# Kernel tuning notes

Hardware: AMD Instinct MI355X
Metric: run time of the kernel (lower is better)

## Reference

```python
import jax, jax.numpy as jnp
from jax import lax

D_MODEL = 1024
BATCH = 4
SEQ = 4096
DEPTH = 2
DEC_BATCH = 128
DEC_SEQ = 8
PAST_LEN = 16384

N_MIXERS = 2
N_ATTN_LAYERS = (DEPTH + 1) // 2
N_RET_LAYERS = DEPTH // 2
PLE_DIM = 256
ROPE_THETA = 10000.0
NORM_EPS = 1e-6
NEG_INF = -1e30
WINDOW = 128
ATTN_HEADS = 16
ATTN_KV_HEADS = 4
ATTN_HEAD_DIM = 64
ATTN_GROUP = ATTN_HEADS // ATTN_KV_HEADS
ATTN_Q_DIM = ATTN_HEADS * ATTN_HEAD_DIM
ATTN_KV_DIM = ATTN_KV_HEADS * ATTN_HEAD_DIM
ATTN_IN_DIM = 2 * ATTN_Q_DIM + 2 * ATTN_KV_DIM
RET_HEADS = 4
RET_QK_DIM = D_MODEL // RET_HEADS
RET_V_DIM = 2 * RET_QK_DIM
RET_VW = RET_HEADS * RET_V_DIM
RET_IN_DIM = 2 * D_MODEL + 2 * RET_VW
RET_CHUNK = 128


def rms_norm(x, g):
    xf = x.astype(jnp.float32)
    y = xf * lax.rsqrt(jnp.mean(xf * xf, axis=-1, keepdims=True) + NORM_EPS)
    return (y * g.astype(jnp.float32)).astype(x.dtype)


def rope(x, pos):
    half = x.shape[-1] // 2
    inv = ROPE_THETA ** (-jnp.arange(half, dtype=jnp.float32) / half)
    ang = pos.astype(jnp.float32)[:, None] * inv[None, :]
    cos = jnp.cos(ang)[None, :, None, :]
    sin = jnp.sin(ang)[None, :, None, :]
    xf = x.astype(jnp.float32)
    x1, x2 = xf[..., :half], xf[..., half:]
    return jnp.concatenate([x1 * cos - x2 * sin, x2 * cos + x1 * sin], axis=-1).astype(x.dtype)


def sink_softmax(s, sink, mask):
    s = jnp.where(mask, s, NEG_INF)
    m = jnp.maximum(jnp.max(s, axis=-1, keepdims=True), sink)
    p = jnp.exp(s - m)
    return p / (jnp.sum(p, axis=-1, keepdims=True) + jnp.exp(sink - m))


def swa_project(h, w_in, pos):
    B, T, _ = h.shape
    z = h @ w_in
    q, k, v, g = jnp.split(z, [ATTN_Q_DIM, ATTN_Q_DIM + ATTN_KV_DIM, ATTN_Q_DIM + 2 * ATTN_KV_DIM], axis=-1)
    q = rope(q.reshape(B, T, ATTN_HEADS, ATTN_HEAD_DIM), pos)
    k = rope(k.reshape(B, T, ATTN_KV_HEADS, ATTN_HEAD_DIM), pos)
    v = v.reshape(B, T, ATTN_KV_HEADS, ATTN_HEAD_DIM)
    return q, k, v, g


def swa_prompt(h, w_in, sinks, w_out):
    B, T, _ = h.shape
    nb = T // WINDOW
    q, k, v, g = swa_project(h, w_in, jnp.arange(T))
    qb = q.reshape(B, nb, WINDOW, ATTN_KV_HEADS, ATTN_GROUP, ATTN_HEAD_DIM)
    kb = k.reshape(B, nb, WINDOW, ATTN_KV_HEADS, ATTN_HEAD_DIM)
    vb = v.reshape(B, nb, WINDOW, ATTN_KV_HEADS, ATTN_HEAD_DIM)
    kp = jnp.concatenate([jnp.zeros_like(kb[:, :1]), kb], axis=1)
    vp = jnp.concatenate([jnp.zeros_like(vb[:, :1]), vb], axis=1)
    k_band = jnp.concatenate([kp[:, :-1], kp[:, 1:]], axis=2)
    v_band = jnp.concatenate([vp[:, :-1], vp[:, 1:]], axis=2)
    s = jnp.einsum('bnqkgd,bnskd->bnkgqs', qb, k_band, preferred_element_type=jnp.float32) * (ATTN_HEAD_DIM ** -0.5)
    qi = jnp.arange(WINDOW)[:, None] + WINDOW
    kj = jnp.arange(2 * WINDOW)[None, :]
    diff = qi - kj
    band = (diff >= 0) & (diff < WINDOW)
    not_before_start = (jnp.arange(nb)[:, None, None] > 0) | (kj[None] >= WINDOW)
    mask = (band[None] & not_before_start)[None, :, None, None]
    sink = sinks.astype(jnp.float32).reshape(ATTN_KV_HEADS, ATTN_GROUP, 1, 1)
    p = sink_softmax(s, sink, mask).astype(v.dtype)
    o = jnp.einsum('bnkgqs,bnskd->bnqkgd', p, v_band).reshape(B, T, ATTN_Q_DIM)
    y = (o * jax.nn.silu(g)) @ w_out
    return y, k[:, T - WINDOW:], v[:, T - WINDOW:]


def swa_sample(h, k_buf, v_buf, w_in, sinks, w_out):
    B, L, _ = h.shape
    pos = PAST_LEN + jnp.arange(L)
    q, k, v, g = swa_project(h, w_in, pos)
    kc = jnp.concatenate([k_buf, k], axis=1)
    vc = jnp.concatenate([v_buf, v], axis=1)
    kpos = jnp.concatenate([PAST_LEN - WINDOW + jnp.arange(WINDOW), pos])
    diff = pos[:, None] - kpos[None, :]
    mask = ((diff >= 0) & (diff < WINDOW))[None, None, None]
    qg = q.reshape(B, L, ATTN_KV_HEADS, ATTN_GROUP, ATTN_HEAD_DIM)
    s = jnp.einsum('bqkgd,bskd->bkgqs', qg, kc, preferred_element_type=jnp.float32) * (ATTN_HEAD_DIM ** -0.5)
    sink = sinks.astype(jnp.float32).reshape(ATTN_KV_HEADS, ATTN_GROUP, 1, 1)
    p = sink_softmax(s, sink, mask).astype(vc.dtype)
    o = jnp.einsum('bkgqs,bskd->bqkgd', p, vc).reshape(B, L, ATTN_Q_DIM)
    y = (o * jax.nn.silu(g)) @ w_out
    return y, kc[:, -WINDOW:], vc[:, -WINDOW:]


def ret_log_gamma():
    return jnp.log1p(-(2.0 ** (-5.0 - jnp.arange(RET_HEADS, dtype=jnp.float32))))


def ret_project(h, w_in, pos):
    B, T, _ = h.shape
    z = h @ w_in
    q, k, v, g = jnp.split(z, [D_MODEL, 2 * D_MODEL, 2 * D_MODEL + RET_VW], axis=-1)
    q = rope(q.reshape(B, T, RET_HEADS, RET_QK_DIM), pos)
    k = rope(k.reshape(B, T, RET_HEADS, RET_QK_DIM), pos) * (RET_QK_DIM ** -0.5)
    v = v.reshape(B, T, RET_HEADS, RET_V_DIM)
    return q, k, v, g


def retention_chunk(state, q, k, v, lg):
    L = q.shape[1]
    q = q.astype(jnp.float32)
    k = k.astype(jnp.float32)
    v = v.astype(jnp.float32)
    idx = jnp.arange(L, dtype=jnp.float32)
    diff = idx[:, None] - idx[None, :]
    dmask = jnp.where(diff[None] >= 0, jnp.exp(jnp.maximum(diff, 0.0)[None] * lg[:, None, None]), 0.0)
    a = jnp.einsum('bqhd,bshd->bhqs', q, k) * dmask[None]
    inner = jnp.einsum('bhqs,bshe->bqhe', a, v)
    cross = jnp.einsum('bqhd,bhde->bqhe', q, state) * jnp.exp((idx + 1.0)[:, None] * lg[None])[None, :, :, None]
    k_dec = k * jnp.exp((L - 1.0 - idx)[:, None] * lg[None])[None, :, :, None]
    new_state = jnp.exp(L * lg)[None, :, None, None] * state + jnp.einsum('bshd,bshe->bhde', k_dec, v)
    return new_state, inner + cross


def ret_output(o, g, w_out, dtype):
    B, T = o.shape[0], o.shape[1]
    mu = jnp.mean(o, axis=-1, keepdims=True)
    var = jnp.mean(jnp.square(o - mu), axis=-1, keepdims=True)
    on = ((o - mu) * lax.rsqrt(var + NORM_EPS)).reshape(B, T, RET_VW).astype(dtype)
    return (on * jax.nn.silu(g)) @ w_out


def ret_prompt(h, w_in, w_out):
    B, T, _ = h.shape
    nc = T // RET_CHUNK
    q, k, v, g = ret_project(h, w_in, jnp.arange(T))
    lg = ret_log_gamma()
    to_chunks = lambda a: jnp.moveaxis(a.reshape(B, nc, RET_CHUNK, a.shape[2], a.shape[3]), 1, 0)

    def step(state, qkv):
        qc, kc, vc = qkv
        return retention_chunk(state, qc, kc, vc, lg)

    state0 = jnp.zeros((B, RET_HEADS, RET_QK_DIM, RET_V_DIM), jnp.float32)
    state, o = lax.scan(step, state0, (to_chunks(q), to_chunks(k), to_chunks(v)))
    o = jnp.moveaxis(o, 0, 1).reshape(B, T, RET_HEADS, RET_V_DIM)
    return ret_output(o, g, w_out, h.dtype), state


def ret_sample(h, state, w_in, w_out):
    L = h.shape[1]
    q, k, v, g = ret_project(h, w_in, PAST_LEN + jnp.arange(L))
    new_state, o = retention_chunk(state.astype(jnp.float32), q, k, v, ret_log_gamma())
    return ret_output(o, g, w_out, h.dtype), new_state.astype(state.dtype)


def residual_update(x, y, p, g_post, w_ple, w_gate):
    x = x + rms_norm(y, g_post)
    return x + jax.nn.sigmoid(x @ w_gate) * (p @ w_ple)


def setup_inputs(seed: int = 0) -> dict:
    key = jax.random.key(seed)
    ks = jax.random.split(key, 18)
    f32 = jnp.float32
    nrm = lambda k, shape, scale: jax.random.normal(k, shape, f32) * scale
    return {
        'x_prompt': nrm(ks[0], (BATCH, SEQ, D_MODEL), 1.0),
        'x_sample': nrm(ks[1], (DEC_BATCH, DEC_SEQ, D_MODEL), 1.0),
        'cache_k_win': nrm(ks[2], (N_ATTN_LAYERS, DEC_BATCH, WINDOW, ATTN_KV_HEADS, ATTN_HEAD_DIM), 1.0),
        'cache_v_win': nrm(ks[3], (N_ATTN_LAYERS, DEC_BATCH, WINDOW, ATTN_KV_HEADS, ATTN_HEAD_DIM), 1.0),
        'state_ret': nrm(ks[4], (N_RET_LAYERS, DEC_BATCH, RET_HEADS, RET_QK_DIM, RET_V_DIM), 0.1),
        'p_prompt': nrm(ks[5], (DEPTH, BATCH, SEQ, PLE_DIM), 1.0),
        'p_sample': nrm(ks[6], (DEPTH, DEC_BATCH, DEC_SEQ, PLE_DIM), 1.0),
        'pre_norm': 1.0 + nrm(ks[7], (DEPTH, D_MODEL), 0.1),
        'post_norm': 1.0 + nrm(ks[8], (DEPTH, D_MODEL), 0.1),
        'w_in_attn': nrm(ks[9], (N_ATTN_LAYERS, D_MODEL, ATTN_IN_DIM), D_MODEL ** -0.5),
        'attn_sinks': nrm(ks[10], (N_ATTN_LAYERS, ATTN_HEADS), 0.5),
        'w_out_attn': nrm(ks[11], (N_ATTN_LAYERS, ATTN_Q_DIM, D_MODEL), ATTN_Q_DIM ** -0.5),
        'w_in_ret': nrm(ks[12], (N_RET_LAYERS, D_MODEL, RET_IN_DIM), D_MODEL ** -0.5),
        'w_out_ret': nrm(ks[13], (N_RET_LAYERS, RET_VW, D_MODEL), RET_VW ** -0.5),
        'w_ple': nrm(ks[14], (DEPTH, PLE_DIM, D_MODEL), PLE_DIM ** -0.5),
        'w_ple_gate': nrm(ks[15], (DEPTH, D_MODEL, D_MODEL), D_MODEL ** -0.5),
    }


def reference(x_prompt, x_sample, cache_k_win, cache_v_win, state_ret, p_prompt, p_sample,
              pre_norm, post_norm, w_in_attn, attn_sinks, w_out_attn, w_in_ret, w_out_ret,
              w_ple, w_ple_gate):
    xp, xs = x_prompt, x_sample
    kwp, vwp, kws, vws, srp, srs = [], [], [], [], [], []
    for i in range(DEPTH):
        j = i // N_MIXERS
        hp = rms_norm(xp, pre_norm[i])
        hs = rms_norm(xs, pre_norm[i])
        if i % N_MIXERS == 0:
            yp, kp, vp = swa_prompt(hp, w_in_attn[j], attn_sinks[j], w_out_attn[j])
            ys, kn, vn = swa_sample(hs, cache_k_win[j], cache_v_win[j], w_in_attn[j], attn_sinks[j], w_out_attn[j])
            kwp.append(kp); vwp.append(vp); kws.append(kn); vws.append(vn)
        else:
            yp, sp = ret_prompt(hp, w_in_ret[j], w_out_ret[j])
            ys, sn = ret_sample(hs, state_ret[j], w_in_ret[j], w_out_ret[j])
            srp.append(sp.astype(state_ret.dtype)); srs.append(sn)
        xp = residual_update(xp, yp, p_prompt[i], post_norm[i], w_ple[i], w_ple_gate[i])
        xs = residual_update(xs, ys, p_sample[i], post_norm[i], w_ple[i], w_ple_gate[i])
    k_win_prompt = jnp.stack(kwp)
    v_win_prompt = jnp.stack(vwp)
    k_win_sample = jnp.stack(kws)
    v_win_sample = jnp.stack(vws)
    ret_state_prompt = jnp.stack(srp)
    ret_state_sample = jnp.stack(srs)
    return (xp, xs, k_win_prompt, v_win_prompt, k_win_sample, v_win_sample, ret_state_prompt, ret_state_sample)
```

## Files before the change

kernel.hip:

```cpp
#include <hip/hip_runtime.h>
#include <hip/hip_cooperative_groups.h>
#include <cstdio>
#include <cstdint>
namespace cg = cooperative_groups;

#define LAS __attribute__((address_space(3)))
typedef unsigned short bf16_t;
typedef short bf16x8 __attribute__((ext_vector_type(8)));
typedef float f32x4 __attribute__((ext_vector_type(4)));
typedef float f32x2 __attribute__((ext_vector_type(2)));
typedef unsigned u32x2 __attribute__((ext_vector_type(2)));
typedef unsigned u32x4 __attribute__((ext_vector_type(4)));

constexpr int MP = 16384, MS = 1024, MT = MP + MS;
constexpr int NT = 512;
#define REP_P0 1
#define REP_GIN 1
#define REP_ATT 1
#define REP_RA 1
#define REP_SYNC 0
#define REP_R3 1
#define REP_SCAN 1
#define REP_ROW 1
#define REP_GN1 1
// ... 450 lines not shown
        ss = wave_sum(ss);
        const float rr = rsqrtf(ss * (1.f / 1024.f) + EPS);
#pragma unroll
        for (int hh = 0; hh < 2; ++hh) { const int c = hh * 512 + lane * 8; const f32x4 g0 = *(const f32x4*)(g + c), g1 = *(const f32x4*)(g + c + 4); u32x4 o;
            o.x = cvt_pk_bf16(v[hh * 8 + 0] * rr * g0[0], v[hh * 8 + 1] * rr * g0[1]); o.y = cvt_pk_bf16(v[hh * 8 + 2] * rr * g0[2], v[hh * 8 + 3] * rr * g0[3]);
            o.z = cvt_pk_bf16(v[hh * 8 + 4] * rr * g1[0], v[hh * 8 + 5] * rr * g1[1]); o.w = cvt_pk_bf16(v[hh * 8 + 6] * rr * g1[2], v[hh * 8 + 7] * rr * g1[3]);
            *(u32x4*)(H + (size_t)row * 1024 + c) = o; }
    }
}
template <bool XB16>
__device__ __forceinline__ void resid_rows(const float* __restrict__ Xa, const float* __restrict__ Xb, const bf16_t* __restrict__ Xh, const bf16_t* __restrict__ Y, const float* __restrict__ g, bf16_t* __restrict__ H, int G) {
    const int tid_o = otid(), wave = tid_o >> 6, lane = tid_o & 63;
    for (int row = blockIdx.x * 8 + wave; row < MT; row += G * 8) {
        const bf16_t* y = Y + (size_t)row * 1024;
        f32x4 v[4]; float ss = 0.f;
#pragma unroll
        for (int i = 0; i < 4; ++i) { const u32x2 yw = *(const u32x2*)(y + lane * 4 + 256 * i); v[i] = (f32x4){bflo(yw.x), bfhi(yw.x), bflo(yw.y), bfhi(yw.y)}; ss += v[i][0] * v[i][0] + v[i][1] * v[i][1] + v[i][2] * v[i][2] + v[i][3] * v[i][3]; }
        ss = wave_sum(ss);
        const float rr = rsqrtf(ss * (1.f / 1024.f) + EPS);
#pragma unroll
        for (int i = 0; i < 4; ++i) { const int c = lane * 4 + 256 * i; const f32x4 gg = *(const f32x4*)(g + c); f32x4 xx;
            if (XB16) { const u32x2 xw = *(const u32x2*)(Xh + (size_t)row * 1024 + c); xx = (f32x4){bflo(xw.x), bfhi(xw.x), bflo(xw.y), bfhi(xw.y)}; }
            else xx = *(const f32x4*)((row < MP ? Xa + (size_t)row * 1024 : Xb + (size_t)(row - MP) * 1024) + c);
            *(u32x2*)(H + (size_t)row * 1024 + c) = pk4(xx + v[i] * rr * gg); }
    }
}

struct SkF32 { float* C; __device__ __forceinline__ void operator()(int row, int col, f32x4 v) const { *(f32x4*)(C + (size_t)row * 1024 + col) = v; } };
struct SkB16 { bf16_t* C; __device__ __forceinline__ void operator()(int row, int col, f32x4 v) const { *(u32x2*)(C + (size_t)row * 1024 + col) = pk4(v); } };
template <bool OB16> struct SkGate { const bf16_t* X1; const bf16_t* PLE; float* O; bf16_t* Ob;
    __device__ __forceinline__ void operator()(int row, int col, f32x4 a) const { const size_t o = (size_t)row * 1024 + col; const u32x2 xw = *(const u32x2*)(X1 + o), pw = *(const u32x2*)(PLE + o);
        const f32x4 x1 = {bflo(xw.x), bfhi(xw.x), bflo(xw.y), bfhi(xw.y)}, pl = {bflo(pw.x), bfhi(pw.x), bflo(pw.y), bfhi(pw.y)}; f32x4 r;
#pragma unroll
        for (int j = 0; j < 4; ++j) r[j] = x1[j] + sigmoid_f(a[j]) * pl[j];
        if (OB16) *(u32x2*)(Ob + o) = pk4(r); else *(f32x4*)(O + o) = r; } };
template <class Epi>
__device__ __forceinline__ void skinny_gemm(LAS unsigned char* lds, const bf16_t* __restrict__ A, const bf16_t* __restrict__ Bt, int K, const Epi& E, int G) {
    LAS float* red = (LAS float*)lds;
    const int tid = otid(), w = tid >> 6, lane = tid & 63, l16 = lane & 15, g = lane >> 4;
    const int KS = K >> 3, nks = KS >> 5;
    for (int u = blockIdx.x; u < 256; u += G) {
        const int row0 = (u >> 4) * 64, col0 = (u & 15) * 64;
        const bf16_t* ap = A + (size_t)(row0 + l16) * K + w * KS + 8 * g;
        const bf16_t* bp = Bt + (size_t)(col0 + l16) * K + w * KS + 8 * g;
        f32x4 acc[4][4];
#pragma unroll
        for (int mt = 0; mt < 4; ++mt)
#pragma unroll
            for (int nt = 0; nt < 4; ++nt) acc[mt][nt] = (f32x4){0.f, 0.f, 0.f, 0.f};
#pragma unroll 4
        for (int ks = 0; ks < nks; ++ks) {
            bf16x8 af[4], bf[4];
#pragma unroll
            for (int t = 0; t < 4; ++t) { af[t] = *(const bf16x8*)(ap + (size_t)(16 * t) * K + 32 * ks); bf[t] = *(const bf16x8*)(bp + (size_t)(16 * t) * K + 32 * ks); }
#pragma unroll
            for (int mt = 0; mt < 4; ++mt)
#pragma unroll
                for (int nt = 0; nt < 4; ++nt) acc[mt][nt] = __builtin_amdgcn_mfma_f32_16x16x32_bf16(bf[nt], af[mt], acc[mt][nt], 0, 0, 0);
        }
        __syncthreads();
#pragma unroll
        for (int mt = 0; mt < 4; ++mt)
#pragma unroll
            for (int nt = 0; nt < 4; ++nt) *(LAS f32x4*)(red + (w * 64 + 16 * mt + l16) * 68 + 16 * nt + 4 * g) = acc[mt][nt];
        __syncthreads();
#pragma unroll
        for (int j = 0; j < 2; ++j) { const int q = tid + 512 * j, row = q >> 4, c4 = (q & 15) * 4; f32x4 sum = *(const LAS f32x4*)(red + row * 68 + c4);
#pragma unroll
            for (int ww = 1; ww < 8; ++ww) sum += *(const LAS f32x4*)(red + (ww * 64 + row) * 68 + c4);
            E(row0 + row, col0 + c4, sum); }
    }
}

__device__ __forceinline__ void attn_prompt(LAS unsigned char* lds, const bf16_t* __restrict__ Zq, const bf16_t* __restrict__ Zk, const bf16_t* __restrict__ Zg, const bf16_t* __restrict__ vTp,
                                            const float* __restrict__ sinks, bf16_t* __restrict__ OG, int G) {
    LAS bf16_t* Ks = (LAS bf16_t*)lds;
    LAS bf16_t* Vt = (LAS bf16_t*)(lds + 256 * 72 * 2);
    const int tid = otid(), w = tid >> 6, lane = tid & 63, l16 = lane & 15, g = lane >> 4;
    for (int it = blockIdx.x; it < 512; it += G) {
        const int kvh = it & 3, nb = (it >> 2) & 31, b = it >> 7;
        __syncthreads();
#pragma unroll
        for (int i = 0; i < 4; ++i) { const int ch = tid + 512 * i, s = ch >> 3, c8 = ch & 7, t = (nb - 1) * 128 + s;
            u32x4 val = {0u, 0u, 0u, 0u}; if (t >= 0) val = *(const u32x4*)(Zk + (size_t)(b * 4096 + t) * 256 + kvh * 64 + c8 * 8);
            *(LAS u32x4*)(Ks + s * 72 + c8 * 8) = val; }
#pragma unroll
        for (int i = 0; i < 4; ++i) { const int ch = tid + 512 * i, d = ch >> 5, s0 = (ch & 31) * 8, t0 = (nb - 1) * 128 + s0;
            u32x4 val = {0u, 0u, 0u, 0u}; if (t0 >= 0) val = *(const u32x4*)(vTp + ((size_t)((b * 4 + kvh) * 64 + d)) * 4096 + t0);
            *(LAS u32x4*)(Vt + d * 264 + s0) = val; }
        __syncthreads();
        const int head = kvh * 4 + (w >> 1);
        const float sk = sinks[head];
        for (int qi = 0; qi < 4; ++qi) {
            const int qt = (w & 1) * 4 + qi;
            const size_t tq = (size_t)b * 4096 + nb * 128 + qt * 16 + l16;
            bf16x8 qf[2];
#pragma unroll
            for (int ks = 0; ks < 2; ++ks) qf[ks] = *(const bf16x8*)(Zq + tq * 1024 + head * 64 + ks * 32 + g * 8);
            f32x4 sa[9];
#pragma unroll
            for (int j = 0; j < 9; ++j) { sa[j] = (f32x4){0.f, 0.f, 0.f, 0.f};
#pragma unroll
                for (int ks = 0; ks < 2; ++ks) { const bf16x8 kf = *(const LAS bf16x8*)(Ks + (16 * (qt + j) + l16) * 72 + ks * 32 + g * 8);
                    sa[j] = __builtin_amdgcn_mfma_f32_16x16x32_bf16(kf, qf[ks], sa[j], 0, 0, 0); } }
            float mx = sk;
#pragma unroll
            for (int j = 0; j < 9; ++j)
#pragma unroll
                for (int r = 0; r < 4; ++r) {
                    bool vis = true;
                    if (j == 0) vis = (4 * g + r) > l16;
                    if (j == 8) vis = (4 * g + r) <= l16;
                    if (nb == 0 && (qt + j) < 8) vis = false;
                    sa[j][r] = vis ? sa[j][r] : -1e30f;
                    mx = fmaxf(mx, sa[j][r]);
                }
            mx = fmaxf(mx, __shfl_xor(mx, 16, 64)); mx = fmaxf(mx, __shfl_xor(mx, 32, 64));
            float sum = 0.f;
#pragma unroll
            for (int j = 0; j < 9; ++j)
#pragma unroll
                for (int r = 0; r < 4; ++r) { const float p = __expf(sa[j][r] - mx); sa[j][r] = p; sum += p; }
            sum += __shfl_xor(sum, 16, 64); sum += __shfl_xor(sum, 32, 64);
            const float inv = 1.f / (sum + __expf(sk - mx));
            f32x4 oa[4];
#pragma unroll
            for (int dt = 0; dt < 4; ++dt) oa[dt] = (f32x4){0.f, 0.f, 0.f, 0.f};
#pragma unroll
            for (int u = 0; u < 5; ++u) {
                u32x4 pw; pw.x = cvt_pk_bf16(sa[2 * u][0], sa[2 * u][1]); pw.y = cvt_pk_bf16(sa[2 * u][2], sa[2 * u][3]);
                if (u < 4) { pw.z = cvt_pk_bf16(sa[2 * u + 1][0], sa[2 * u + 1][1]); pw.w = cvt_pk_bf16(sa[2 * u + 1][2], sa[2 * u + 1][3]); } else { pw.z = 0u; pw.w = 0u; }
                const bf16x8 pf = __builtin_bit_cast(bf16x8, pw);
                const int k0 = 16 * (qt + 2 * u) + 4 * g, k1 = (u < 4) ? k0 + 16 : k0;
#pragma unroll
                for (int dt = 0; dt < 4; ++dt) {
                    const u32x2 v0 = *(const LAS u32x2*)(Vt + (16 * dt + l16) * 264 + k0), v1 = *(const LAS u32x2*)(Vt + (16 * dt + l16) * 264 + k1);
                    u32x4 vw; vw.x = v0.x; vw.y = v0.y; vw.z = v1.x; vw.w = v1.y;
                    oa[dt] = __builtin_amdgcn_mfma_f32_16x16x32_bf16(__builtin_bit_cast(bf16x8, vw), pf, oa[dt], 0, 0, 0);
                }
            }
#pragma unroll
            for (int dt = 0; dt < 4; ++dt) {
                const size_t o = tq * 1024 + head * 64 + 16 * dt + 4 * g;
                const u32x2 gw = *(const u32x2*)(Zg + o);
                f32x4 r; r[0] = oa[dt][0] * inv * bflo(gw.x); r[1] = oa[dt][1] * inv * bfhi(gw.x); r[2] = oa[dt][2] * inv * bflo(gw.y); r[3] = oa[dt][3] * inv * bfhi(gw.y);
                *(u32x2*)(OG + o) = pk4(r);
            }
        }
    }
}

__device__ __forceinline__ void attn_sample(LAS unsigned char* lds, const Params& P, const bf16_t* __restrict__ Zq, const bf16_t* __restrict__ Zk, const bf16_t* __restrict__ Zg, const bf16_t* __restrict__ vTs,
                                            bf16_t* __restrict__ OG, int G) {
    LAS float* Kc = (LAS float*)lds;
    LAS float* Vc = Kc + 136 * 68;
    LAS float* Qs = Vc + 136 * 68;
    LAS float* Sc = Qs + 32 * 68;
    const int tid = otid();
    for (int it = blockIdx.x; it < 512; it += G) {
        const int bs = it >> 2, kvh = it & 3;
        __syncthreads();
#pragma unroll
        for (int i = 0; i < 4; ++i) { const int ch = tid + 512 * i, j = ch >> 4, d4 = (ch & 15) * 4;
            const size_t src = ((size_t)(bs * 128 + j) * 4 + kvh) * 64 + d4;
            const f32x4 kv = *(const f32x4*)(P.cache_k + src), vv = *(const f32x4*)(P.cache_v + src);
            *(LAS f32x4*)(Kc + j * 68 + d4) = kv; *(LAS f32x4*)(Vc + j * 68 + d4) = vv;
            if (j >= 8) { const size_t dst = ((size_t)(bs * 128 + j - 8) * 4 + kvh) * 64 + d4; *(f32x4*)(P.out + OFF_KWS + dst) = kv; *(f32x4*)(P.out + OFF_VWS + dst) = vv; } }
        { const int l = tid >> 6, d = tid & 63;
          Kc[(128 + l) * 68 + d] = bf2f(Zk[(size_t)(MP + bs * 8 + l) * 256 + kvh * 64 + d]);
          Vc[(128 + l) * 68 + d] = bf2f(vTs[((size_t)((bs * 4 + kvh) * 64 + d)) * 8 + l]); }
#pragma unroll
        for (int i = 0; i < 4; ++i) { const int e = tid + 512 * i, rr = e >> 6, d = e & 63, hq = rr >> 3, l = rr & 7;
            Qs[rr * 68 + d] = bf2f(Zq[(size_t)(MP + bs * 8 + l) * 1024 + (kvh * 4 + hq) * 64 + d]); }
        __syncthreads();
        const int rr = tid >> 4, kl = tid & 15, l = rr & 7, hq = rr >> 3, head = kvh * 4 + hq;
        const float sk = P.sinks[head];
        float mx = sk;
#pragma unroll 1
        for (int m = 0; m < 9; ++m) {
            const int key = kl + 16 * m;
            if (key < 136) {
                float dot = -1e30f;
                const bool vis = key < 128 ? (key > l) : ((key - 128) <= l);
                if (vis) { float a = 0.f;
#pragma unroll
                    for (int d4 = 0; d4 < 16; ++d4) { const f32x4 q = *(const LAS f32x4*)(Qs + rr * 68 + d4 * 4), k = *(const LAS f32x4*)(Kc + key * 68 + d4 * 4); a += q[0] * k[0] + q[1] * k[1] + q[2] * k[2] + q[3] * k[3]; }
                    dot = a; }
                Sc[rr * 140 + key] = dot; mx = fmaxf(mx, dot);
            }
        }
#pragma unroll
        for (int o = 1; o < 16; o <<= 1) mx = fmaxf(mx, __shfl_xor(mx, o, 64));
        float sum = 0.f;
#pragma unroll 1
        for (int m = 0; m < 9; ++m) { const int key = kl + 16 * m;
            if (key < 136) { const float sv = Sc[rr * 140 + key]; const float p = sv > -1e29f ? __expf(sv - mx) : 0.f; sum += p; Sc[rr * 140 + key] = p; } }
#pragma unroll
        for (int o = 1; o < 16; o <<= 1) sum += __shfl_xor(sum, o, 64);
        const float inv = 1.f / (sum + __expf(sk - mx));
        __syncthreads();
        f32x4 o = {0.f, 0.f, 0.f, 0.f};
        for (int key = 0; key < 136; ++key) { const float p = Sc[rr * 140 + key]; const f32x4 v = *(const LAS f32x4*)(Vc + key * 68 + kl * 4); o += v * p; }
        const size_t oo = (size_t)(MP + bs * 8 + l) * 1024 + head * 64 + kl * 4;
        const u32x2 gw = *(const u32x2*)(Zg + oo);
        f32x4 r; r[0] = o[0] * inv * bflo(gw.x); r[1] = o[1] * inv * bfhi(gw.x); r[2] = o[2] * inv * bflo(gw.y); r[3] = o[3] * inv * bfhi(gw.y);
        *(u32x2*)(OG + oo) = pk4(r);
    }
}

__device__ __forceinline__ void ret_A(LAS unsigned char* lds, const bf16_t* __restrict__ Zq, const bf16_t* __restrict__ Zk, bf16_t* __restrict__ ABUF, bf16_t* __restrict__ KDT, int G) {
    LAS bf16_t* Qs = (LAS bf16_t*)lds;
    LAS bf16_t* Ks = (LAS bf16_t*)(lds + 128 * 264 * 2);
    const int tid = otid(), w = tid >> 6, lane = tid & 63, l16 = lane & 15, g = lane >> 4;
    for (int it = blockIdx.x; it < 512; it += G) {
        const int c = it & 31, h = (it >> 5) & 3, b = it >> 7;
        const float lg = ret_lg(h);
        const size_t tok0 = (size_t)b * 4096 + c * 128;
        __syncthreads();
#pragma unroll
        for (int i = 0; i < 8; ++i) { const int ch = tid + 512 * i, s = ch >> 5, c8 = (ch & 31) * 8; const size_t src = (tok0 + s) * 1024 + h * 256 + c8;
            *(LAS u32x4*)(Qs + s * 264 + c8) = *(const u32x4*)(Zq + src); *(LAS u32x4*)(Ks + s * 264 + c8) = *(const u32x4*)(Zk + src); }
        __syncthreads();
        const int i_row = 16 * w + l16;
#pragma unroll
        for (int nt = 0; nt < 8; ++nt) {
            f32x4 a = {0.f, 0.f, 0.f, 0.f};
            if (nt <= w) {
#pragma unroll
                for (int ks = 0; ks < 8; ++ks) { const bf16x8 kf = *(const LAS bf16x8*)(Ks + (16 * nt + l16) * 264 + ks * 32 + g * 8), qf = *(const LAS bf16x8*)(Qs + i_row * 264 + ks * 32 + g * 8);
                    a = __builtin_amdgcn_mfma_f32_16x16x32_bf16(kf, qf, a, 0, 0, 0); }
#pragma unroll
                for (int r = 0; r < 4; ++r) { const int s = 16 * nt + 4 * g + r; a[r] = (s <= i_row) ? a[r] * __expf((float)(i_row - s) * lg) : 0.f; }
            }
            *(u32x2*)(ABUF + ((size_t)it * 128 + i_row) * 128 + 16 * nt + 4 * g) = pk4(a);
        }
        { const int d = tid & 255, sg0 = tid >> 8;
#pragma unroll
          for (int k = 0; k < 8; ++k) { const int s0 = 8 * (sg0 + 2 * k); float v[8];
#pragma unroll
              for (int jj = 0; jj < 8; ++jj) v[jj] = bf2f(Ks[(s0 + jj) * 264 + d]) * __expf((float)(127 - s0 - jj) * lg);
              u32x4 wv; wv.x = cvt_pk_bf16(v[0], v[1]); wv.y = cvt_pk_bf16(v[2], v[3]); wv.z = cvt_pk_bf16(v[4], v[5]); wv.w = cvt_pk_bf16(v[6], v[7]);
              *(u32x4*)(KDT + ((size_t)it * 256 + d) * 128 + s0) = wv; } }
    }
}

__device__ __forceinline__ void ret_scan_unit(LAS unsigned char* lds, int u, const bf16_t* __restrict__ vTp, const bf16_t* __restrict__ KDT, bf16_t* __restrict__ SC, float* __restrict__ out) {
    LAS bf16_t* VT = (LAS bf16_t*)lds;
    const int tid = otid(), w = tid >> 6, lane = tid & 63, l16 = lane & 15, g = lane >> 4;
    const int xcd = u & 7, jj = u >> 3, bh = xcd * 2 + (jj >> 3), es = jj & 7, h = bh & 3;
    const float lg = ret_lg(h), g128 = __expf(128.f * lg);
    __syncthreads();
    const bf16_t* vrow = vTp + ((size_t)bh * 512 + es * 64 + (tid >> 3)) * 4096 + (tid & 7) * 16;
    LAS bf16_t* vdst = VT + (tid >> 3) * 136 + (tid & 7) * 16;
    { const u32x4 a = *(const u32x4*)vrow, bq = *(const u32x4*)(vrow + 8); *(LAS u32x4*)vdst = a; *(LAS u32x4*)(vdst + 8) = bq; }
    f32x4 sacc[2][4];
#pragma unroll
    for (int dt = 0; dt < 2; ++dt)
#pragma unroll
        for (int et = 0; et < 4; ++et) sacc[dt][et] = (f32x4){0.f, 0.f, 0.f, 0.f};
    const bf16_t* kptr = KDT + ((size_t)bh * 32 * 256 + 32 * w + l16) * 128 + 8 * g;
    bf16_t* scp = SC + (((size_t)bh * 32) * 512 + es * 64 + l16) * 256 + 32 * w + 4 * g;
    bf16x8 kf[2][4], kn[2][4];
#pragma unroll
    for (int dt = 0; dt < 2; ++dt)
#pragma unroll
        for (int ks = 0; ks < 4; ++ks) { kf[dt][ks] = *(const bf16x8*)(kptr + dt * 2048 + 32 * ks); kn[dt][ks] = kf[dt][ks]; }
    __syncthreads();
    for (int c = 0; c < 32; ++c) {
        const int buf = c & 1;
        u32x4 nv0 = {0u, 0u, 0u, 0u}, nv1 = {0u, 0u, 0u, 0u};
        if (c < 31) { nv0 = *(const u32x4*)(vrow + (c + 1) * 128); nv1 = *(const u32x4*)(vrow + (c + 1) * 128 + 8);
#pragma unroll
            for (int dt = 0; dt < 2; ++dt)
#pragma unroll
                for (int ks = 0; ks < 4; ++ks) kn[dt][ks] = *(const bf16x8*)(kptr + (size_t)(c + 1) * 256 * 128 + dt * 2048 + 32 * ks); }
        asm volatile("" ::: "memory");
        const LAS bf16_t* VTb = VT + buf * 64 * 136;
#pragma unroll
        for (int dt = 0; dt < 2; ++dt)
#pragma unroll
            for (int et = 0; et < 4; ++et) sacc[dt][et] *= g128;
#pragma unroll
        for (int et = 0; et < 4; ++et)
#pragma unroll
            for (int ks = 0; ks < 4; ++ks) { const bf16x8 vf = *(const LAS bf16x8*)(VTb + (16 * et + l16) * 136 + 32 * ks + 8 * g);
#pragma unroll
                for (int dt = 0; dt < 2; ++dt) sacc[dt][et] = __builtin_amdgcn_mfma_f32_16x16x32_bf16(kf[dt][ks], vf, sacc[dt][et], 0, 0, 0); }
        if (c < 31) {
#pragma unroll
            for (int dt = 0; dt < 2; ++dt)
#pragma unroll
                for (int et = 0; et < 4; ++et) *(u32x2*)(scp + (size_t)(c + 1) * 512 * 256 + (size_t)(16 * et) * 256 + 16 * dt) = pk4(sacc[dt][et]);
            LAS bf16_t* d2 = vdst + (buf ^ 1) * 64 * 136; *(LAS u32x4*)d2 = nv0; *(LAS u32x4*)(d2 + 8) = nv1;
        }
        lds_barrier();
#pragma unroll
        for (int dt = 0; dt < 2; ++dt)
#pragma unroll
            for (int ks = 0; ks < 4; ++ks) kf[dt][ks] = kn[dt][ks];
    }
#pragma unroll
    for (int dt = 0; dt < 2; ++dt)
#pragma unroll
        for (int et = 0; et < 4; ++et)
#pragma unroll
            for (int r = 0; r < 4; ++r) out[OFF_RSP + ((size_t)bh * 256 + 32 * w + 16 * dt + 4 * g + r) * 512 + es * 64 + 16 * et + l16] = sacc[dt][et][r];
}

__device__ __forceinline__ void ret_out_items(LAS unsigned char* lds, const bf16_t* __restrict__ Zq, const bf16_t* __restrict__ vTp, const bf16_t* __restrict__ ABUF, const bf16_t* __restrict__ SC, bf16_t* __restrict__ ORET, int G) {
    LAS bf16_t* VS = (LAS bf16_t*)lds;
    LAS bf16_t* SS = (LAS bf16_t*)(lds + 2 * 64 * 136 * 2);
    for (int it = blockIdx.x; it < 512; it += G) {
        const int tid = otid(), w = tid >> 6, lane = tid & 63, l16 = lane & 15, g = lane >> 4;
        const int bh = it >> 5, c = it & 31, b = bh >> 2, h = bh & 3;
        const float lg = ret_lg(h), gi = __expf((float)(16 * w + l16 + 1) * lg);
        bf16x8 af[4], qf[8];
        { const bf16_t* aptr = ABUF + (((size_t)bh * 32 + c) * 128 + 16 * w + l16) * 128 + 8 * g;
          const bf16_t* qptr = Zq + ((size_t)b * 4096 + c * 128 + 16 * w + l16) * 1024 + h * 256 + 8 * g;
#pragma unroll
          for (int ks = 0; ks < 4; ++ks) af[ks] = *(const bf16x8*)(aptr + 32 * ks);
#pragma unroll
          for (int kd = 0; kd < 8; ++kd) qf[kd] = *(const bf16x8*)(qptr + 32 * kd); }
        const bf16_t* vsrc = vTp + ((size_t)bh * 512 + (tid >> 4)) * 4096 + c * 128 + (tid & 15) * 8;
        const bf16_t* ssrc = SC + (((size_t)bh * 32 + c) * 512 + (tid >> 5)) * 256 + (tid & 31) * 8;
        LAS bf16_t* vd = VS + (tid >> 4) * 136 + (tid & 15) * 8; LAS bf16_t* sd = SS + (tid >> 5) * 264 + (tid & 31) * 8;
        bf16_t* optr = ORET + ((size_t)b * 4096 + c * 128 + 16 * w + l16) * 2048 + h * 512 + 4 * g;
        u32x4 rv[2], rs[4];
#pragma unroll
        for (int j = 0; j < 2; ++j) rv[j] = *(const u32x4*)(vsrc + (size_t)(32 * j) * 4096);
#pragma unroll
        for (int j = 0; j < 4; ++j) rs[j] = *(const u32x4*)(ssrc + (size_t)(16 * j) * 256);
        __syncthreads();
#pragma unroll
        for (int j = 0; j < 2; ++j) *(LAS u32x4*)(vd + 32 * j * 136) = rv[j];
#pragma unroll
        for (int j = 0; j < 4; ++j) *(LAS u32x4*)(sd + 16 * j * 264) = rs[j];
        __syncthreads();
        for (int es = 0; es < 8; ++es) {
            const int buf = es & 1;
            if (es < 7) {
#pragma unroll
                for (int j = 0; j < 2; ++j) rv[j] = *(const u32x4*)(vsrc + (size_t)((es + 1) * 64 + 32 * j) * 4096);
#pragma unroll
                for (int j = 0; j < 4; ++j) rs[j] = *(const u32x4*)(ssrc + (size_t)((es + 1) * 64 + 16 * j) * 256);
            }
            asm volatile("" ::: "memory");
            const LAS bf16_t* VSb = VS + buf * 64 * 136; const LAS bf16_t* SSb = SS + buf * 64 * 264;
#pragma unroll
            for (int et = 0; et < 4; ++et) {
                f32x4 oin = {0.f, 0.f, 0.f, 0.f}, ocr = {0.f, 0.f, 0.f, 0.f};
#pragma unroll
                for (int ks = 0; ks < 4; ++ks) { const bf16x8 vf = *(const LAS bf16x8*)(VSb + (16 * et + l16) * 136 + 32 * ks + 8 * g); oin = __builtin_amdgcn_mfma_f32_16x16x32_bf16(vf, af[ks], oin, 0, 0, 0); }
                if (c > 0) {
#pragma unroll
                    for (int kd = 0; kd < 8; ++kd) { const bf16x8 sf = *(const LAS bf16x8*)(SSb + (16 * et + l16) * 264 + 32 * kd + 8 * g); ocr = __builtin_amdgcn_mfma_f32_16x16x32_bf16(sf, qf[kd], ocr, 0, 0, 0); }
                }
                *(u32x2*)(optr + es * 64 + 16 * et) = pk4(oin + ocr * gi);
            }
            if (es < 7) {
#pragma unroll
                for (int j = 0; j < 2; ++j) *(LAS u32x4*)(vd + ((buf ^ 1) * 64 + 32 * j) * 136) = rv[j];
#pragma unroll
                for (int j = 0; j < 4; ++j) *(LAS u32x4*)(sd + ((buf ^ 1) * 64 + 16 * j) * 264) = rs[j];
            }
            lds_barrier();
        }
    }
}

__device__ __forceinline__ void ret_sample(LAS unsigned char* lds, const Params& P, const bf16_t* __restrict__ Zq, const bf16_t* __restrict__ Zk, const bf16_t* __restrict__ vTs, bf16_t* __restrict__ ORET, unsigned* ctr, unsigned* done, unsigned target) {
    LAS float* qs = (LAS float*)lds;
    LAS float* kds = qs + 2048;
    LAS float* A8 = kds + 2048;
    LAS float* red = A8 + 64;
    volatile LAS int* slot = (volatile LAS int*)(lds + LDS_BYTES - 32);
    for (;;) {
        const int tid = otid();
        __syncthreads();
        if (tid == 0) *slot = (done && xb_ld(done) >= target) ? 512 : (int)atomicAdd(ctr, 1u);
        __syncthreads();
        const int it = *slot;
        if (it >= 512) break;
        const int bs = it >> 2, h = it & 3;
        const float lg = ret_lg(h), g8 = __expf(8.f * lg), ig8 = __expf(-8.f * lg);
#pragma unroll
        for (int k = 0; k < 4; ++k) { const int e = tid + 512 * k, i = e >> 8, d = e & 255; const size_t src = (size_t)(MP + bs * 8 + i) * 1024 + h * 256 + d;
            qs[d * 8 + i] = bf2f(Zq[src]) * __expf((float)(i + 1) * lg); kds[d * 8 + i] = bf2f(Zk[src]) * __expf((float)(7 - i) * lg); }
        __syncthreads();
        if (tid < 64) { const int i = tid >> 3, s = tid & 7; float a = 0.f;
            if (s <= i) { for (int d = 0; d < 256; ++d) a += qs[d * 8 + i] * kds[d * 8 + s]; a *= ig8; }
            A8[tid] = a; }
        const int eg = tid & 127, dp = tid >> 7, e0 = 4 * eg;
        f32x4 vq[8];
#pragma unroll
        for (int jj = 0; jj < 4; ++jj) { const u32x4 wv = *(const u32x4*)(vTs + ((size_t)((bs * 4 + h) * 512 + e0 + jj)) * 8);
            vq[0][jj] = bflo(wv.x); vq[1][jj] = bfhi(wv.x); vq[2][jj] = bflo(wv.y); vq[3][jj] = bfhi(wv.y); vq[4][jj] = bflo(wv.z); vq[5][jj] = bfhi(wv.z); vq[6][jj] = bflo(wv.w); vq[7][jj] = bfhi(wv.w); }
        f32x4 cr[8];
#pragma unroll
        for (int i = 0; i < 8; ++i) cr[i] = (f32x4){0.f, 0.f, 0.f, 0.f};
        const size_t sbase = ((size_t)(bs * 4 + h) * 256 + dp * 64) * 512 + e0;
        const float* __restrict__ sp = P.state_ret + sbase; float* __restrict__ op = P.out + OFF_RSS + sbase;
        f32x4 sta[8];
#pragma unroll
        for (int j = 0; j < 8; ++j) sta[j] = __builtin_nontemporal_load((const f32x4*)(sp + (size_t)j * 512));
#pragma unroll 1
        for (int d0 = 0; d0 < 64; d0 += 8) {
            const bool more = d0 + 8 < 64;
#pragma unroll
            for (int j = 0; j < 8; ++j) {
                const int d = dp * 64 + d0 + j; const f32x4 st = sta[j];
                if (more) sta[j] = __builtin_nontemporal_load((const f32x4*)(sp + (size_t)(d0 + 8 + j) * 512));
                const f32x4 qa = *(const LAS f32x4*)(qs + d * 8), qb = *(const LAS f32x4*)(qs + d * 8 + 4), ka = *(const LAS f32x4*)(kds + d * 8), kb = *(const LAS f32x4*)(kds + d * 8 + 4);
                const float q8[8] = {qa[0], qa[1], qa[2], qa[3], qb[0], qb[1], qb[2], qb[3]}, k8[8] = {ka[0], ka[1], ka[2], ka[3], kb[0], kb[1], kb[2], kb[3]};
                f32x4 ns = st * g8;
#pragma unroll
                for (int s2 = 0; s2 < 8; ++s2) ns += vq[s2] * k8[s2];
                __builtin_nontemporal_store(ns, (f32x4*)(op + (size_t)(d0 + j) * 512));
#pragma unroll
                for (int i = 0; i < 8; ++i) cr[i] += st * q8[i];
                asm volatile("" ::: "memory");
            }
        }
#pragma unroll
        for (int i = 0; i < 8; ++i) *(LAS f32x4*)(red + (dp * 8 + i) * 512 + e0) = cr[i];
        __syncthreads();
        { const int i = tid >> 6, e8 = (tid & 63) * 8;
          float o[8];
#pragma unroll
          for (int jj = 0; jj < 8; ++jj) o[jj] = red[(0 * 8 + i) * 512 + e8 + jj] + red[(1 * 8 + i) * 512 + e8 + jj] + red[(2 * 8 + i) * 512 + e8 + jj] + red[(3 * 8 + i) * 512 + e8 + jj];
#pragma unroll
          for (int jj = 0; jj < 8; ++jj) { const u32x4 wv = *(const u32x4*)(vTs + ((size_t)((bs * 4 + h) * 512 + e8 + jj)) * 8);
              const float v8[8] = {bflo(wv.x), bfhi(wv.x), bflo(wv.y), bfhi(wv.y), bflo(wv.z), bfhi(wv.z), bflo(wv.w), bfhi(wv.w)};
#pragma unroll
              for (int s = 0; s < 8; ++s) o[jj] += A8[i * 8 + s] * v8[s]; }
          bf16_t* dst = ORET + (size_t)(MP + bs * 8 + i) * 2048 + h * 512 + e8;
          u32x4 ow; ow.x = cvt_pk_bf16(o[0], o[1]); ow.y = cvt_pk_bf16(o[2], o[3]); ow.z = cvt_pk_bf16(o[4], o[5]); ow.w = cvt_pk_bf16(o[6], o[7]); *(u32x4*)dst = ow; }
    }
}

__device__ __forceinline__ void ret_gnorm(const bf16_t* __restrict__ ORET, const bf16_t* __restrict__ Zg, bf16_t* __restrict__ OG, int G) {
    const int tid_o = otid(), wave = tid_o >> 6, lane = tid_o & 63;
    for (int task = blockIdx.x * 8 + wave; task < MT * 4; task += G * 8) {
        const size_t o = (size_t)(task >> 2) * 2048 + (task & 3) * 512 + lane * 8;
        const u32x4 ow = *(const u32x4*)(ORET + o); const f32x4 a = {bflo(ow.x), bfhi(ow.x), bflo(ow.y), bfhi(ow.y)}, b = {bflo(ow.z), bfhi(ow.z), bflo(ow.w), bfhi(ow.w)};
        const float mu = wave_sum(a[0] + a[1] + a[2] + a[3] + b[0] + b[1] + b[2] + b[3]) * (1.f / 512.f);
        const f32x4 da = a - mu, db = b - mu;
        const float var = wave_sum(da[0] * da[0] + da[1] * da[1] + da[2] * da[2] + da[3] * da[3] + db[0] * db[0] + db[1] * db[1] + db[2] * db[2] + db[3] * db[3]) * (1.f / 512.f);
        const float rs = rsqrtf(var + EPS);
        const u32x4 gw = *(const u32x4*)(Zg + o);
        u32x4 r;
        r.x = cvt_pk_bf16(da[0] * rs * bflo(gw.x), da[1] * rs * bfhi(gw.x)); r.y = cvt_pk_bf16(da[2] * rs * bflo(gw.y), da[3] * rs * bfhi(gw.y));
        r.z = cvt_pk_bf16(db[0] * rs * bflo(gw.z), db[1] * rs * bfhi(gw.z)); r.w = cvt_pk_bf16(db[2] * rs * bflo(gw.w), db[3] * rs * bfhi(gw.w));
        *(u32x4*)(OG + o) = r;
    }
}

__global__ void __launch_bounds__(NT) hybrid_fwd(Params P) {
    extern __shared__ __attribute__((aligned(16))) unsigned char lds_raw[];
    LAS unsigned char* lds = (LAS unsigned char*)lds_raw;
    cg::grid_group grid = cg::this_grid();
    const int G = gridDim.x, tid = threadIdx.x;
    unsigned char* ws = P.ws;
    bf16_t* WT_IN_ATTN = (bf16_t*)(ws + WS_WT_IN_ATTN); bf16_t* WT_OUT_ATTN = (bf16_t*)(ws + WS_WT_OUT_ATTN); bf16_t* WT_IN_RET = (bf16_t*)(ws + WS_WT_IN_RET); bf16_t* WT_OUT_RET = (bf16_t*)(ws + WS_WT_OUT_RET);
    bf16_t* WT_GATE = (bf16_t*)(ws + WS_WT_GATE); bf16_t* WT_PLE = (bf16_t*)(ws + WS_WT_PLE);
    float* TABA = (float*)(ws + WS_TABA); float* TABR = (float*)(ws + WS_TABR);
    bf16_t* H = (bf16_t*)(ws + WS_H); bf16_t* PB = (bf16_t*)(ws + WS_PB);
    bf16_t* PLE = (bf16_t*)(ws + WS_PLE); bf16_t* Y = (bf16_t*)(ws + WS_Y); bf16_t* X2 = (bf16_t*)(ws + WS_X2);
    bf16_t* OG = (bf16_t*)(ws + WS_OG); bf16_t* ZQ = (bf16_t*)(ws + WS_ZQ); bf16_t* ZK = (bf16_t*)(ws + WS_ZK); bf16_t* ZG = (bf16_t*)(ws + WS_ZG);
    bf16_t* VTP = (bf16_t*)(ws + WS_VTP); bf16_t* VTS = (bf16_t*)(ws + WS_VTS); bf16_t* ABUF = (bf16_t*)(ws + WS_ABUF); bf16_t* KDT = (bf16_t*)(ws + WS_KDT); bf16_t* ORET = (bf16_t*)(ws + WS_ORET);
    bf16_t* SC = (bf16_t*)(ws + WS_Y);
    pg8::StaticOrder SO;
    volatile LAS unsigned* bst = (volatile LAS unsigned*)(lds + LDS_BYTES - 16);
    if (tid < 4) bst[tid] = 0u;
    __syncthreads();
    const XcdBarrier xbar = xcd_barrier_post((unsigned*)(ws + WS_BAR), bst);
#define GSYNC() xcd_barrier(xbar)

for (int rep_ = 0; rep_ < REP_P0; ++rep_) {
    {
        LAS float* T = (LAS float*)lds;
        const int ttid = otid(), nn = ttid & 63, kq = ttid >> 6, kk2 = (ttid & 31) * 2, nq = ttid >> 5;
#define TILE_DESC(t_, W_, Wt_, K_, N_, perm_, tl_) do { \
        if ((t_) < 640) { W_ = P.w_in_attn; Wt_ = WT_IN_ATTN; K_ = 1024; N_ = 2560; perm_ = true; tl_ = (t_); } \
        else if ((t_) < 896) { W_ = P.w_out_attn; Wt_ = WT_OUT_ATTN; K_ = 1024; N_ = 1024; perm_ = false; tl_ = (t_) - 640; } \
        else if ((t_) < 2432) { W_ = P.w_in_ret; Wt_ = WT_IN_RET; K_ = 1024; N_ = 6144; perm_ = false; tl_ = (t_) - 896; } \
        else if ((t_) < 2944) { W_ = P.w_out_ret; Wt_ = WT_OUT_RET; K_ = 2048; N_ = 1024; perm_ = false; tl_ = (t_) - 2432; } \
        else if ((t_) < 3200) { W_ = P.w_gate; Wt_ = WT_GATE; K_ = 1024; N_ = 1024; perm_ = false; tl_ = (t_) - 2944; } \
        else if ((t_) < 3456) { W_ = P.w_gate + 1024 * 1024; Wt_ = WT_GATE + 1024 * 1024; K_ = 1024; N_ = 1024; perm_ = false; tl_ = (t_) - 3200; } \
        else if ((t_) < 3520) { W_ = P.w_ple; Wt_ = WT_PLE; K_ = 256; N_ = 1024; perm_ = false; tl_ = (t_) - 3456; } \
        else { W_ = P.w_ple + 256 * 1024; Wt_ = WT_PLE + 1024 * 256; K_ = 256; N_ = 1024; perm_ = false; tl_ = (t_) - 3520; } } while (0)
#define TILE_LOAD(W_, N_, perm_, tl_, r_) do { const int ntn_ = (N_) >> 6, n0_ = ((tl_) % ntn_) * 64, k0_ = ((tl_) / ntn_) * 64, nd_ = n0_ + nn; int ns_ = nd_; \
        if ((perm_) && nd_ < 1280) { const int p_ = nd_ & 63; ns_ = (nd_ - p_) + (p_ >> 5) * 16 + (p_ & 15) + ((p_ >> 4) & 1) * 32; } \
        _Pragma("unroll") for (int i_ = 0; i_ < 8; ++i_) r_[i_] = (W_)[(size_t)(k0_ + kq + 8 * i_) * (N_) + ns_]; } while (0)
        float r[8];
        const float* Wc; bf16_t* Wtc; int Kc, Nc, tlc; bool pc;
        int t = blockIdx.x;
        if (t < 3584) { TILE_DESC(t, Wc, Wtc, Kc, Nc, pc, tlc); TILE_LOAD(Wc, Nc, pc, tlc, r); }
        for (; t < 3584; t += G) {
            __syncthreads();
#pragma unroll
            for (int i = 0; i < 8; ++i) T[(kq + 8 * i) * 65 + nn] = r[i];
            __syncthreads();
            const int ntn = Nc >> 6, n0 = (tlc % ntn) * 64, k0 = (tlc / ntn) * 64; bf16_t* Wto = Wtc; const int Ko = Kc;
            if (t + G < 3584) { TILE_DESC(t + G, Wc, Wtc, Kc, Nc, pc, tlc); TILE_LOAD(Wc, Nc, pc, tlc, r); }
#pragma unroll
            for (int i = 0; i < 4; ++i) { const int n2 = nq + 16 * i; *(unsigned*)(Wto + (size_t)(n0 + n2) * Ko + k0 + kk2) = cvt_pk_bf16(T[kk2 * 65 + n2], T[(kk2 + 1) * 65 + n2]); }
        }
        __syncthreads();
#undef TILE_DESC
#undef TILE_LOAD
    }
// ... 112 lines not shown
```

Baseline: 1.235 ms.

## Use MFMA for sample attention and stage retention stores through LDS

Measured after the change: 1.213 ms. No clear change (-1.7%).

```diff
diff --git a/kernel.hip b/kernel.hip
--- a/kernel.hip
+++ b/kernel.hip
@@ -626,59 +626,82 @@
 
 __device__ __forceinline__ void attn_sample(LAS unsigned char* lds, const Params& P, const bf16_t* __restrict__ Zq, const bf16_t* __restrict__ Zk, const bf16_t* __restrict__ Zg, const bf16_t* __restrict__ vTs,
                                             bf16_t* __restrict__ OG, int G) {
-    LAS float* Kc = (LAS float*)lds;
-    LAS float* Vc = Kc + 136 * 68;
-    LAS float* Qs = Vc + 136 * 68;
-    LAS float* Sc = Qs + 32 * 68;
-    const int tid = otid();
-    for (int it = blockIdx.x; it < 512; it += G) {
-        const int bs = it >> 2, kvh = it & 3;
-        __syncthreads();
-#pragma unroll
-        for (int i = 0; i < 4; ++i) { const int ch = tid + 512 * i, j = ch >> 4, d4 = (ch & 15) * 4;
-            const size_t src = ((size_t)(bs * 128 + j) * 4 + kvh) * 64 + d4;
-            const f32x4 kv = *(const f32x4*)(P.cache_k + src), vv = *(const f32x4*)(P.cache_v + src);
-            *(LAS f32x4*)(Kc + j * 68 + d4) = kv; *(LAS f32x4*)(Vc + j * 68 + d4) = vv;
-            if (j >= 8) { const size_t dst = ((size_t)(bs * 128 + j - 8) * 4 + kvh) * 64 + d4; *(f32x4*)(P.out + OFF_KWS + dst) = kv; *(f32x4*)(P.out + OFF_VWS + dst) = vv; } }
-        { const int l = tid >> 6, d = tid & 63;
-          Kc[(128 + l) * 68 + d] = bf2f(Zk[(size_t)(MP + bs * 8 + l) * 256 + kvh * 64 + d]);
-          Vc[(128 + l) * 68 + d] = bf2f(vTs[((size_t)((bs * 4 + kvh) * 64 + d)) * 8 + l]); }
-#pragma unroll
-        for (int i = 0; i < 4; ++i) { const int e = tid + 512 * i, rr = e >> 6, d = e & 63, hq = rr >> 3, l = rr & 7;
-            Qs[rr * 68 + d] = bf2f(Zq[(size_t)(MP + bs * 8 + l) * 1024 + (kvh * 4 + hq) * 64 + d]); }
-        __syncthreads();
-        const int rr = tid >> 4, kl = tid & 15, l = rr & 7, hq = rr >> 3, head = kvh * 4 + hq;
-        const float sk = P.sinks[head];
-        float mx = sk;
-#pragma unroll 1
-        for (int m = 0; m < 9; ++m) {
-            const int key = kl + 16 * m;
-            if (key < 136) {
-                float dot = -1e30f;
-                const bool vis = key < 128 ? (key > l) : ((key - 128) <= l);
-                if (vis) { float a = 0.f;
-#pragma unroll
-                    for (int d4 = 0; d4 < 16; ++d4) { const f32x4 q = *(const LAS f32x4*)(Qs + rr * 68 + d4 * 4), k = *(const LAS f32x4*)(Kc + key * 68 + d4 * 4); a += q[0] * k[0] + q[1] * k[1] + q[2] * k[2] + q[3] * k[3]; }
-                    dot = a; }
-                Sc[rr * 140 + key] = dot; mx = fmaxf(mx, dot);
+    constexpr int KS_B = 144 * 72 * 2, VT_B = 64 * 152 * 2, SLOT_B = KS_B + VT_B;
+    for (int pr = blockIdx.x; pr < 256; pr += G) {
+        const int tid = otid(), w = tid >> 6, lane = tid & 63, l16 = lane & 15, g = lane >> 4;
+        __syncthreads();
+#pragma unroll
+        for (int sl = 0; sl < 2; ++sl) {
+            const int it = 2 * pr + sl, bs = it >> 2, kvh = it & 3;
+            LAS bf16_t* Ks = (LAS bf16_t*)(lds + sl * SLOT_B); LAS bf16_t* Vt = (LAS bf16_t*)(lds + sl * SLOT_B + KS_B);
+#pragma unroll
+            for (int i = 0; i < 4; ++i) { const int ch = tid + 512 * i, j = ch >> 4, d4 = (ch & 15) * 4;
+                const size_t src = ((size_t)(bs * 128 + j) * 4 + kvh) * 64 + d4;
+                const f32x4 kv = *(const f32x4*)(P.cache_k + src), vv = *(const f32x4*)(P.cache_v + src);
+                if (j >= 8) { const size_t dst = ((size_t)(bs * 128 + j - 8) * 4 + kvh) * 64 + d4; *(f32x4*)(P.out + OFF_KWS + dst) = kv; *(f32x4*)(P.out + OFF_VWS + dst) = vv; }
+                *(LAS u32x2*)(Ks + j * 72 + d4) = pk4(kv);
+                const u32x2 vw = pk4(vv);
+                Vt[(d4 + 0) * 152 + j] = (bf16_t)(vw.x & 0xffffu); Vt[(d4 + 1) * 152 + j] = (bf16_t)(vw.x >> 16); Vt[(d4 + 2) * 152 + j] = (bf16_t)(vw.y & 0xffffu); Vt[(d4 + 3) * 152 + j] = (bf16_t)(vw.y >> 16); }
+            { const int l = tid >> 6, d = tid & 63;
+              Ks[(128 + l) * 72 + d] = Zk[(size_t)(MP + bs * 8 + l) * 256 + kvh * 64 + d]; Ks[(136 + l) * 72 + d] = 0; }
+            if (tid < 64) { const u32x4 nv = *(const u32x4*)(vTs + ((size_t)((bs * 4 + kvh) * 64 + tid)) * 8);
+                *(LAS u32x4*)(Vt + tid * 152 + 128) = nv; *(LAS u32x4*)(Vt + tid * 152 + 136) = (u32x4){0u, 0u, 0u, 0u}; *(LAS u32x4*)(Vt + tid * 152 + 144) = (u32x4){0u, 0u, 0u, 0u}; }
+        }
+        __syncthreads();
+        if (w < 4) {
+            const int sl = w >> 1, t = w & 1, it = 2 * pr + sl, bs = it >> 2, kvh = it & 3;
+            const LAS bf16_t* Ks = (const LAS bf16_t*)(lds + sl * SLOT_B); const LAS bf16_t* Vt = (const LAS bf16_t*)(lds + sl * SLOT_B + KS_B);
+            const int hq = 2 * t + (l16 >> 3), l = l16 & 7, head = kvh * 4 + hq;
+            const size_t tq = (size_t)(MP + bs * 8 + l);
+            const float sk = P.sinks[head];
+            bf16x8 qf[2];
+#pragma unroll
+            for (int ks = 0; ks < 2; ++ks) qf[ks] = *(const bf16x8*)(Zq + tq * 1024 + head * 64 + ks * 32 + g * 8);
+            f32x4 sa[9];
+#pragma unroll
+            for (int j = 0; j < 9; ++j) { sa[j] = (f32x4){0.f, 0.f, 0.f, 0.f};
+#pragma unroll
+                for (int ks = 0; ks < 2; ++ks) { const bf16x8 kf = *(const LAS bf16x8*)(Ks + (16 * j + l16) * 72 + ks * 32 + g * 8);
+                    sa[j] = __builtin_amdgcn_mfma_f32_16x16x32_bf16(kf, qf[ks], sa[j], 0, 0, 0); } }
+            float mx = sk;
+#pragma unroll
+            for (int j = 0; j < 9; ++j)
+#pragma unroll
+                for (int r = 0; r < 4; ++r) { const int key = 16 * j + 4 * g + r;
+                    const bool vis = (j < 8) ? (key > l) : (key - 128 <= l);
+                    sa[j][r] = vis ? sa[j][r] : -1e30f; mx = fmaxf(mx, sa[j][r]); }
+            mx = fmaxf(mx, __shfl_xor(mx, 16, 64)); mx = fmaxf(mx, __shfl_xor(mx, 32, 64));
+            float sum = 0.f;
+#pragma unroll
+            for (int j = 0; j < 9; ++j)
+#pragma unroll
+                for (int r = 0; r < 4; ++r) { const float p = __expf(sa[j][r] - mx); sa[j][r] = p; sum += p; }
+            sum += __shfl_xor(sum, 16, 64); sum += __shfl_xor(sum, 32, 64);
+            const float inv = 1.f / (sum + __expf(sk - mx));
+            f32x4 oa[4];
+#pragma unroll
+            for (int dt = 0; dt < 4; ++dt) oa[dt] = (f32x4){0.f, 0.f, 0.f, 0.f};
+#pragma unroll
+            for (int u = 0; u < 5; ++u) {
+                u32x4 pw; pw.x = cvt_pk_bf16(sa[2 * u][0], sa[2 * u][1]); pw.y = cvt_pk_bf16(sa[2 * u][2], sa[2 * u][3]);
+                if (u < 4) { pw.z = cvt_pk_bf16(sa[2 * u + 1][0], sa[2 * u + 1][1]); pw.w = cvt_pk_bf16(sa[2 * u + 1][2], sa[2 * u + 1][3]); } else { pw.z = 0u; pw.w = 0u; }
+                const bf16x8 pf = __builtin_bit_cast(bf16x8, pw);
+                const int k0 = 32 * u + 4 * g, k1 = (u < 4) ? k0 + 16 : k0;
+#pragma unroll
+                for (int dt = 0; dt < 4; ++dt) {
+                    const u32x2 v0 = *(const LAS u32x2*)(Vt + (16 * dt + l16) * 152 + k0), v1 = *(const LAS u32x2*)(Vt + (16 * dt + l16) * 152 + k1);
+                    u32x4 vw; vw.x = v0.x; vw.y = v0.y; vw.z = v1.x; vw.w = v1.y;
+                    oa[dt] = __builtin_amdgcn_mfma_f32_16x16x32_bf16(__builtin_bit_cast(bf16x8, vw), pf, oa[dt], 0, 0, 0);
+                }
             }
-        }
-#pragma unroll
-        for (int o = 1; o < 16; o <<= 1) mx = fmaxf(mx, __shfl_xor(mx, o, 64));
-        float sum = 0.f;
-#pragma unroll 1
-        for (int m = 0; m < 9; ++m) { const int key = kl + 16 * m;
-            if (key < 136) { const float sv = Sc[rr * 140 + key]; const float p = sv > -1e29f ? __expf(sv - mx) : 0.f; sum += p; Sc[rr * 140 + key] = p; } }
-#pragma unroll
-        for (int o = 1; o < 16; o <<= 1) sum += __shfl_xor(sum, o, 64);
-        const float inv = 1.f / (sum + __expf(sk - mx));
-        __syncthreads();
-        f32x4 o = {0.f, 0.f, 0.f, 0.f};
-        for (int key = 0; key < 136; ++key) { const float p = Sc[rr * 140 + key]; const f32x4 v = *(const LAS f32x4*)(Vc + key * 68 + kl * 4); o += v * p; }
-        const size_t oo = (size_t)(MP + bs * 8 + l) * 1024 + head * 64 + kl * 4;
-        const u32x2 gw = *(const u32x2*)(Zg + oo);
-        f32x4 r; r[0] = o[0] * inv * bflo(gw.x); r[1] = o[1] * inv * bfhi(gw.x); r[2] = o[2] * inv * bflo(gw.y); r[3] = o[3] * inv * bfhi(gw.y);
-        *(u32x2*)(OG + oo) = pk4(r);
+#pragma unroll
+            for (int dt = 0; dt < 4; ++dt) {
+                const size_t o = tq * 1024 + head * 64 + 16 * dt + 4 * g;
+                const u32x2 gw = *(const u32x2*)(Zg + o);
+                f32x4 r; r[0] = oa[dt][0] * inv * bflo(gw.x); r[1] = oa[dt][1] * inv * bfhi(gw.x); r[2] = oa[dt][2] * inv * bflo(gw.y); r[3] = oa[dt][3] * inv * bfhi(gw.y);
+                *(u32x2*)(OG + o) = pk4(r);
+            }
+        }
     }
 }
 
@@ -720,6 +743,7 @@
 
 __device__ __forceinline__ void ret_scan_unit(LAS unsigned char* lds, int u, const bf16_t* __restrict__ vTp, const bf16_t* __restrict__ KDT, bf16_t* __restrict__ SC, float* __restrict__ out) {
     LAS bf16_t* VT = (LAS bf16_t*)lds;
+    LAS bf16_t* ST = (LAS bf16_t*)(lds + 2 * 64 * 136 * 2);
     const int tid = otid(), w = tid >> 6, lane = tid & 63, l16 = lane & 15, g = lane >> 4;
     const int xcd = u & 7, jj = u >> 3, bh = xcd * 2 + (jj >> 3), es = jj & 7, h = bh & 3;
     const float lg = ret_lg(h), g128 = __expf(128.f * lg);
@@ -733,7 +757,7 @@
 #pragma unroll
         for (int et = 0; et < 4; ++et) sacc[dt][et] = (f32x4){0.f, 0.f, 0.f, 0.f};
     const bf16_t* kptr = KDT + ((size_t)bh * 32 * 256 + 32 * w + l16) * 128 + 8 * g;
-    bf16_t* scp = SC + (((size_t)bh * 32) * 512 + es * 64 + l16) * 256 + 32 * w + 4 * g;
+    bf16_t* scp = SC + (((size_t)bh * 32) * 512 + es * 64 + (tid >> 5)) * 256 + (tid & 31) * 8;
     bf16x8 kf[2][4], kn[2][4];
 #pragma unroll
     for (int dt = 0; dt < 2; ++dt)
@@ -748,6 +772,10 @@
             for (int dt = 0; dt < 2; ++dt)
 #pragma unroll
                 for (int ks = 0; ks < 4; ++ks) kn[dt][ks] = *(const bf16x8*)(kptr + (size_t)(c + 1) * 256 * 128 + dt * 2048 + 32 * ks); }
+        if (c > 0) {
+#pragma unroll
+            for (int k = 0; k < 4; ++k) { const u32x4 sv = *(const LAS u32x4*)(ST + (((c - 1) & 1) * 64 + (tid >> 5) + 16 * k) * 264 + (tid & 31) * 8);
+                *(u32x4*)(scp + (size_t)c * 512 * 256 + (size_t)(16 * k) * 256) = sv; } }
         asm volatile("" ::: "memory");
         const LAS bf16_t* VTb = VT + buf * 64 * 136;
 #pragma unroll
@@ -764,7 +792,7 @@
 #pragma unroll
             for (int dt = 0; dt < 2; ++dt)
 #pragma unroll
-                for (int et = 0; et < 4; ++et) *(u32x2*)(scp + (size_t)(c + 1) * 512 * 256 + (size_t)(16 * et) * 256 + 16 * dt) = pk4(sacc[dt][et]);
+                for (int et = 0; et < 4; ++et) *(LAS u32x2*)(ST + (buf * 64 + 16 * et + l16) * 264 + 32 * w + 16 * dt + 4 * g) = pk4(sacc[dt][et]);
             LAS bf16_t* d2 = vdst + (buf ^ 1) * 64 * 136; *(LAS u32x4*)d2 = nv0; *(LAS u32x4*)(d2 + 8) = nv1;
         }
         lds_barrier();
@@ -798,7 +826,8 @@
         const bf16_t* vsrc = vTp + ((size_t)bh * 512 + (tid >> 4)) * 4096 + c * 128 + (tid & 15) * 8;
         const bf16_t* ssrc = SC + (((size_t)bh * 32 + c) * 512 + (tid >> 5)) * 256 + (tid & 31) * 8;
         LAS bf16_t* vd = VS + (tid >> 4) * 136 + (tid & 15) * 8; LAS bf16_t* sd = SS + (tid >> 5) * 264 + (tid & 31) * 8;
-        bf16_t* optr = ORET + ((size_t)b * 4096 + c * 128 + 16 * w + l16) * 2048 + h * 512 + 4 * g;
+        LAS bf16_t* OW = (LAS bf16_t*)(lds + 2 * 64 * 136 * 2 + 2 * 64 * 264 * 2) + w * (16 * 72);
+        bf16_t* optr = ORET + ((size_t)b * 4096 + c * 128 + 16 * w + (lane >> 3)) * 2048 + h * 512 + (lane & 7) * 8;
         u32x4 rv[2], rs[4];
 #pragma unroll
         for (int j = 0; j < 2; ++j) rv[j] = *(const u32x4*)(vsrc + (size_t)(32 * j) * 4096);
@@ -829,8 +858,12 @@
 #pragma unroll
                     for (int kd = 0; kd < 8; ++kd) { const bf16x8 sf = *(const LAS bf16x8*)(SSb + (16 * et + l16) * 264 + 32 * kd + 8 * g); ocr = __builtin_amdgcn_mfma_f32_16x16x32_bf16(sf, qf[kd], ocr, 0, 0, 0); }
                 }
-                *(u32x2*)(optr + es * 64 + 16 * et) = pk4(oin + ocr * gi);
+                *(LAS u32x2*)(OW + l16 * 72 + 16 * et + 4 * g) = pk4(oin + ocr * gi);
             }
+            asm volatile("s_waitcnt lgkmcnt(0)" ::: "memory");
+#pragma unroll
+            for (int k = 0; k < 2; ++k) { const u32x4 ov = *(const LAS u32x4*)(OW + ((lane >> 3) + 8 * k) * 72 + (lane & 7) * 8); *(u32x4*)(optr + (size_t)(8 * k) * 2048 + es * 64) = ov; }
+            asm volatile("" ::: "memory");
             if (es < 7) {
 #pragma unroll
                 for (int j = 0; j < 2; ++j) *(LAS u32x4*)(vd + ((buf ^ 1) * 64 + 32 * j) * 136) = rv[j];
```
